# Kernel tuning notes

Hardware: AMD Instinct MI355X
Metric: run time of the kernel (lower is better)

## Reference

```python
"""Hybrid YOCO-style decoder trunk: stick-breaking self-attention layers, then forgetting-attention layers that share one K/V.

Inputs:
  x    (BATCH, SEQ, D_MODEL) float32, the residual stream
  mem  (BATCH, 256, D_MODEL) float32, fixed memory tokens
  plus learned parameters (see setup_inputs).
Output: (BATCH, SEQ, D_MODEL), the final-RMSNorm'd residual stream after DEPTH layers.

Layers 0..N_A-1 (mixer A) use causal stick-breaking attention (8 heads) plus 4 memory
cross-attention heads. After the last A layer (including its MLP), one shared RMSNorm and
projection produce K, V and per-head forget gates. Every later layer (mixer B) runs FoX
forgetting attention (8 heads) with its own queries against that shared K/V, plus 4 memory
cross-attention heads. In every layer the head-group outputs are concatenated and passed
through one output projection, followed by a squared-ReLU MLP. All sub-layers are
pre-RMSNorm with plain residual adds, and one final RMSNorm is applied at the end.
Causal self-attention is evaluated in 128-query blocks; query blocks are grouped into
spans of GROUP_Q positions, and each span only reads the key prefix it can see.
"""
import math
import jax, jax.numpy as jnp
from jax import lax

D_MODEL = 1024
BATCH = 2
SEQ = 16384
DEPTH = 4

HEAD_DIM = 64
N_MIX_HEADS = 8
N_MEM_HEADS = 4
MIX_WIDTH = N_MIX_HEADS * HEAD_DIM
MEM_WIDTH = N_MEM_HEADS * HEAD_DIM
MERGED_WIDTH = MIX_WIDTH + MEM_WIDTH
N_MEM = 256
D_FF = 4 * D_MODEL
BLOCK_Q = 128
GROUP_Q = 1024
N_A = DEPTH // 2
N_B = DEPTH - N_A
W_IN_A = 3 * MIX_WIDTH + MEM_WIDTH
W_IN_B = MIX_WIDTH + MEM_WIDTH
W_KV_SHARED = 2 * MIX_WIDTH + N_MIX_HEADS
EPS = 1e-6
NEG_INF = -1e30
FORGET_BIAS_INIT = 2.0


def rms_norm(x, g):
    xf = x.astype(jnp.float32)
    y = xf * lax.rsqrt(jnp.mean(xf * xf, axis=-1, keepdims=True) + EPS) * g.astype(jnp.float32)
    return y.astype(x.dtype)


def split_heads(t, n_heads):
    b, s, _ = t.shape
    return t.reshape(b, s, n_heads, HEAD_DIM).transpose(0, 2, 1, 3)


def merge_heads(t):
    b, h, s, d = t.shape
    return t.transpose(0, 2, 1, 3).reshape(b, s, h * d)


def to_blocks(t):
    b, h, s = t.shape[:3]
    t = t.reshape((b, h, s // BLOCK_Q, BLOCK_Q) + t.shape[3:])
    return jnp.moveaxis(t, 2, 0)


def from_blocks(t):
    nb, b, h, blk, d = t.shape
    return jnp.moveaxis(t, 0, 2).reshape(b, h, nb * blk, d)


def causal_sweep(block_fn, q_side, kv_side):
    """Apply block_fn(*q_block_args, t0, *kv_prefix) over 128-query blocks.
    q_side: arrays (B, H, S, ...) split per query block; kv_side: arrays (B, H, S, ...)
    sliced to the key prefix visible to each GROUP_Q query span."""
    s_len = q_side[0].shape[2]
    outs = []
    for g0 in range(0, s_len, GROUP_Q):
        g1 = min(g0 + GROUP_Q, s_len)
        kv_g = tuple(t[:, :, :g1] for t in kv_side)
        q_blocks = tuple(to_blocks(t[:, :, g0:g1]) for t in q_side)
        starts = g0 + jnp.arange((g1 - g0) // BLOCK_Q) * BLOCK_Q

        def body(args, kv_g=kv_g):
            return block_fn(*args, *kv_g)

        outs.append(from_blocks(lax.map(body, q_blocks + (starts,))))
    return jnp.concatenate(outs, axis=2)


def _stick_breaking_block(q_blk, t0, k, v):
    scale = 1.0 / math.sqrt(HEAD_DIM)
    z = jnp.einsum('bhqd,bhkd->bhqk', q_blk, k).astype(jnp.float32) * scale
    key_pos = jnp.arange(k.shape[2])
    t_pos = t0 + jnp.arange(BLOCK_Q)
    mask = key_pos[None, :] < t_pos[:, None]
    log_one_minus = jnp.where(mask, jax.nn.log_sigmoid(-z), 0.0)
    between = lax.cumsum(log_one_minus, axis=3, reverse=True) - log_one_minus
    w = jnp.where(mask, jnp.exp(jax.nn.log_sigmoid(z) + between), 0.0)
    return jnp.einsum('bhqk,bhkd->bhqd', w.astype(v.dtype), v)


def stick_breaking_attention(q, k, v):
    """q, k, v: (B, H, S, d). o_t = sum_{s<t} beta_ts * prod_{s<j<t} (1 - beta_tj) * v_s."""
    return causal_sweep(_stick_breaking_block, (q,), (k, v))


def _forgetting_block(q_blk, c_blk, t0, k, v, c_k):
    scale = 1.0 / math.sqrt(HEAD_DIM)
    z = jnp.einsum('bhqd,bhkd->bhqk', q_blk, k).astype(jnp.float32) * scale
    z = z + c_blk[..., :, None] - c_k[:, :, None, :]
    key_pos = jnp.arange(k.shape[2])
    t_pos = t0 + jnp.arange(BLOCK_Q)
    mask = key_pos[None, :] <= t_pos[:, None]
    p = jax.nn.softmax(jnp.where(mask, z, NEG_INF), axis=-1)
    return jnp.einsum('bhqk,bhkd->bhqd', p.astype(v.dtype), v)


def forgetting_attention(q, k, v, log_f_cum):
    """q, k, v: (B, H, S, d); log_f_cum: (B, H, S) float32 inclusive cumsum of log f.
    logit[t,s] = q_t.k_s/sqrt(d) + (c_t - c_s) for s <= t; softmax over s."""
    return causal_sweep(_forgetting_block, (q, log_f_cum), (k, v, log_f_cum))


def memory_attention(q_mem, mem_k, mem_v):
    """q_mem: (B, S, Hm, d); mem_k, mem_v: (B, M, Hm, d) -> (B, S, Hm*d)."""
    scale = 1.0 / math.sqrt(HEAD_DIM)
    s = jnp.einsum('bshd,bmhd->bhsm', q_mem, mem_k).astype(jnp.float32) * scale
    p = jax.nn.softmax(s, axis=-1)
    o = jnp.einsum('bhsm,bmhd->bshd', p.astype(mem_v.dtype), mem_v)
    b, sl = q_mem.shape[:2]
    return o.reshape(b, sl, MEM_WIDTH)


def squared_relu_mlp(x, w1, w2):
    h = jnp.square(jax.nn.relu(x @ w1))
    return h @ w2


def setup_inputs(seed: int = 0) -> dict:
    key = jax.random.key(seed)
    ks = jax.random.split(key, 16)
    f32 = jnp.float32
    nrm = lambda k, shape, s: (jax.random.normal(k, shape, f32) * s).astype(f32)
    x = jax.random.normal(ks[0], (BATCH, SEQ, D_MODEL), f32)
    mem = jax.random.normal(ks[1], (BATCH, N_MEM, D_MODEL), f32)
    norm1_g = 1.0 + nrm(ks[2], (DEPTH, D_MODEL), 0.02)
    w_in_a = nrm(ks[3], (N_A, D_MODEL, W_IN_A), D_MODEL ** -0.5)
    w_in_b = nrm(ks[4], (N_B, D_MODEL, W_IN_B), D_MODEL ** -0.5)
    w_mem_kv = nrm(ks[5], (DEPTH, D_MODEL, 2 * MEM_WIDTH), D_MODEL ** -0.5)
    mem_norm_g = 1.0 + nrm(ks[6], (DEPTH, D_MODEL), 0.02)
    w_o = nrm(ks[7], (DEPTH, MERGED_WIDTH, D_MODEL), MERGED_WIDTH ** -0.5)
    norm2_g = 1.0 + nrm(ks[8], (DEPTH, D_MODEL), 0.02)
    w_mlp1 = nrm(ks[9], (DEPTH, D_MODEL, D_FF), D_MODEL ** -0.5)
    w_mlp2 = nrm(ks[10], (DEPTH, D_FF, D_MODEL), D_FF ** -0.5)
    kv_norm_g = 1.0 + nrm(ks[11], (D_MODEL,), 0.02)
    w_kv_shared = nrm(ks[12], (D_MODEL, W_KV_SHARED), D_MODEL ** -0.5)
    b_f = FORGET_BIAS_INIT + nrm(ks[13], (N_MIX_HEADS,), 0.1)
    final_norm_g = 1.0 + nrm(ks[14], (D_MODEL,), 0.02)
    return {"x": x, "mem": mem, "norm1_g": norm1_g, "w_in_a": w_in_a, "w_in_b": w_in_b,
            "w_mem_kv": w_mem_kv, "mem_norm_g": mem_norm_g, "w_o": w_o, "norm2_g": norm2_g,
            "w_mlp1": w_mlp1, "w_mlp2": w_mlp2, "kv_norm_g": kv_norm_g,
            "w_kv_shared": w_kv_shared, "b_f": b_f, "final_norm_g": final_norm_g}


def reference(x, mem, norm1_g, w_in_a, w_in_b, w_mem_kv, mem_norm_g, w_o, norm2_g,
              w_mlp1, w_mlp2, kv_norm_g, w_kv_shared, b_f, final_norm_g):
    b, s_len, _ = x.shape
    m_len = mem.shape[1]
    h = x
    k_sh = v_sh = log_f_cum = None
    for l in range(DEPTH):
        if l == N_A:
            hs = rms_norm(h, kv_norm_g)
            kvf = hs @ w_kv_shared
            k_sh = split_heads(kvf[..., :MIX_WIDTH], N_MIX_HEADS)
            v_sh = split_heads(kvf[..., MIX_WIDTH:2 * MIX_WIDTH], N_MIX_HEADS)
            f_logit = kvf[..., 2 * MIX_WIDTH:].astype(jnp.float32) + b_f.astype(jnp.float32)
            log_f_cum = jnp.moveaxis(lax.cumsum(jax.nn.log_sigmoid(f_logit), axis=1), 1, 2)

        hn = rms_norm(h, norm1_g[l])
        mkv = rms_norm(mem, mem_norm_g[l]) @ w_mem_kv[l]
        mem_k = mkv[..., :MEM_WIDTH].reshape(b, m_len, N_MEM_HEADS, HEAD_DIM)
        mem_v = mkv[..., MEM_WIDTH:].reshape(b, m_len, N_MEM_HEADS, HEAD_DIM)

        if l < N_A:
            proj = hn @ w_in_a[l]
            q = split_heads(proj[..., :MIX_WIDTH], N_MIX_HEADS)
            k = split_heads(proj[..., MIX_WIDTH:2 * MIX_WIDTH], N_MIX_HEADS)
            v = split_heads(proj[..., 2 * MIX_WIDTH:3 * MIX_WIDTH], N_MIX_HEADS)
            q_mem = proj[..., 3 * MIX_WIDTH:]
            mix = stick_breaking_attention(q, k, v)
        else:
            proj = hn @ w_in_b[l - N_A]
            q = split_heads(proj[..., :MIX_WIDTH], N_MIX_HEADS)
            q_mem = proj[..., MIX_WIDTH:]
            mix = forgetting_attention(q, k_sh, v_sh, log_f_cum)

        mem_out = memory_attention(q_mem.reshape(b, s_len, N_MEM_HEADS, HEAD_DIM), mem_k, mem_v)
        merged = jnp.concatenate([merge_heads(mix), mem_out], axis=-1)
        h = h + merged @ w_o[l]
        h = h + squared_relu_mlp(rms_norm(h, norm2_g[l]), w_mlp1[l], w_mlp2[l])
    return rms_norm(h, final_norm_g)
```

## Files before the change

### kernel.hip

```cpp
#include <hip/hip_runtime.h>
#include <hip/hip_cooperative_groups.h>
#include <cstdio>
#include <cstdint>
namespace cg = cooperative_groups;
namespace pg8 {
#define PG8_LAS __attribute__((address_space(3)))
typedef unsigned short bf16_t;
typedef short bf16x8 __attribute__((ext_vector_type(8)));
typedef float f32x4 __attribute__((ext_vector_type(4)));
typedef unsigned u32x4 __attribute__((ext_vector_type(4)));
constexpr int BM = 256, BK = 64, HALF = 128, HTB = HALF * BK * 2  , STAGE_BYTES = 8 * HTB, NXCD = 8, WGM = 8;

__host__ __device__ __forceinline__ int lds_byte(int r, int c) { const int st = (r >> 4) * 2 + (c >> 5), rr = r & 15, cc = c & 31, ob = rr * 64 + cc * 2; return st * 1024 + (ob ^ (((ob >> 9) & 1) << 5)); }
__host__ __device__ __forceinline__ void stage_rc(int b, int& R, int& C) { const int st = b / 1024, sb = b % 1024, swz = sb ^ (((sb >> 9) & 1) << 5); R = (st >> 1) * 16 + swz / 64; C = (st & 1) * 32 + (swz % 64) / 2; }
__host__ __device__ __forceinline__ int perm32(int rho) { const int n = rho >> 4, i = rho & 15; return 8 * (i >> 2) + 4 * n + (i & 3); }

struct Unit { int pm, pn; };
struct Gemm { const bf16_t* A; const bf16_t* Bt; int M, N, K; };

struct StaticOrder {
    int nM, nN, nwg, G, c;
    __host__ __device__ void init(int M, int N, int G_, int c_) { nM = M / BM; nN = N / BM; nwg = nM * nN; G = G_; c = c_; }
    __host__ __device__ bool next(int i, Unit& u) const {
        const long L = (long)i * G + c; if (L >= nwg) return false;
// ... 34 lines not shown
                } else {
                    bf16_t* rowp = base + (size_t)row * ld + col0;
#pragma unroll
                    for (int bj = 0; bj < 2; ++bj) {
                        f32x4 v0 = acc[ai][bj][m][0] * rs, v1 = acc[ai][bj][m][1] * rs;
                        if (act) {
#pragma unroll
                            for (int j = 0; j < 4; ++j) { const float a = fmaxf(v0[j], 0.f), b = fmaxf(v1[j], 0.f); v0[j] = a * a; v1[j] = b * b; }
                        }
                        u32x4 w; w.x = cvt_pk_bf16(v0[0], v0[1]); w.y = cvt_pk_bf16(v0[2], v0[3]); w.z = cvt_pk_bf16(v1[0], v1[1]); w.w = cvt_pk_bf16(v1[2], v1[3]);
                        *(PG8_GAS u32x4*)(rowp + bj * HALF) = w;
                    }
                }
            }
    }
};
__device__ __forceinline__ float bf_lo(unsigned w) { return __uint_as_float(w << 16); }
__device__ __forceinline__ float bf_hi(unsigned w) { return __uint_as_float(w & 0xffff0000u); }
struct EpiRes {
    static constexpr bool PERM = false, AFTER_DRAIN = false;
    bf16_t* hb; float* ss; PG8_LAS float* red;
    __device__ __forceinline__ void operator()(const f32x4 (&acc)[2][2][4][2], const Unit& u, int wr, int wc, int fr, int fq) const {
        const int col0 = u.pn * BM + wc * 32 + 4 * fq;
#pragma unroll
        for (int ai = 0; ai < 2; ++ai) {
            u32x2 b[4][2][2];
#pragma unroll
            for (int m = 0; m < 4; ++m) {
                const size_t off = (size_t)(u.pm * BM + ai * HALF + wr * 64 + m * 16 + fr) * 1024 + col0;
#pragma unroll
                for (int bj = 0; bj < 2; ++bj)
#pragma unroll
                    for (int n = 0; n < 2; ++n) b[m][bj][n] = *(const PG8_GAS u32x2*)(hb + off + bj * HALF + n * 16);
            }
#pragma unroll
            for (int m = 0; m < 4; ++m) {
                const int rt = ai * HALF + wr * 64 + m * 16 + fr; const size_t off = (size_t)(u.pm * BM + rt) * 1024 + col0; float q = 0.f;
#pragma unroll
                for (int bj = 0; bj < 2; ++bj)
#pragma unroll
                    for (int n = 0; n < 2; ++n) {
                        const f32x4 a = acc[ai][bj][m][n]; const u32x2 bb = b[m][bj][n];
                        u32x2 w; w.x = cvt_pk_bf16(bf_lo(bb.x) + a[0], bf_hi(bb.x) + a[1]); w.y = cvt_pk_bf16(bf_lo(bb.y) + a[2], bf_hi(bb.y) + a[3]);
                        *(PG8_GAS u32x2*)(hb + off + bj * HALF + n * 16) = w;
                        const float o0 = bf_lo(w.x), o1 = bf_hi(w.x), o2 = bf_lo(w.y), o3 = bf_hi(w.y);
                        q += (o0 * o0 + o1 * o1) + (o2 * o2 + o3 * o3);
                    }
                q += __shfl_xor(q, 16); q += __shfl_xor(q, 32);
                if (fq == 0) red[rt * 4 + wc] = q;
            }
            asm volatile("" ::: "memory");
        }
        asm volatile("s_waitcnt lgkmcnt(0)" ::: "memory"); __builtin_amdgcn_s_barrier(); asm volatile("" ::: "memory");
        const int t = threadIdx.x;
        if (t < 256) { const f32x4 v = *(const PG8_LAS f32x4*)(red + t * 4); *(PG8_GAS float*)(ss + (size_t)(u.pm * BM + t) * 4 + u.pn) = (v[0] + v[1]) + (v[2] + v[3]); }
    }
};
template <class Epi, class Sched, bool ALIGN_EPI = false, bool SP2 = false>
__device__ __forceinline__ void gemm_phase(PG8_LAS unsigned char* lds, const Gemm g, const Sched& S, const Epi& E) {
    int tid_l = threadIdx.x; asm volatile("" : "+v"(tid_l));
    const int tid = tid_l, wid = __builtin_amdgcn_readfirstlane(tid >> 6), lane = tid & 63, wr = wid >> 2, wc = wid & 3, fr = lane & 15, fq = lane >> 4;
    const int K = g.K, nt = K / BK;
    unsigned voffA[2], voffB[2];
#pragma unroll
    for (int i = 0; i < 2; ++i) { int R, C; stage_rc(tid * 16 + i * 8192, R, C); const int Rb = Epi::PERM ? ((R & ~31) + perm32(R & 31)) : R;
        voffA[i] = (unsigned)(R * K + C) * 2u; voffB[i] = (unsigned)(Rb * K + C) * 2u; }
    const size_t kstep = (size_t)(BK * 2);
    const size_t hstep = (size_t)HALF * K * 2;
    const size_t tstep = 2 * hstep;
    const unsigned ldsw = (unsigned)wid * 1024u;
    const int aoff = lds_byte(wr * 64 + fr, fq * 8), boff = lds_byte(wc * 32 + fr, fq * 8);
#define PG8_SA(b, h) (((b) * 2 + (h)) * HTB)
#define PG8_SB(b, h) ((4 + (b) * 2 + (h)) * HTB)
#define PG8_STAGE(bufoff, gbase, voff) do { _Pragma("unroll") for (int _i = 0; _i < 2; ++_i) \
        __builtin_amdgcn_global_load_lds((const unsigned*)((const char*)(gbase) + (voff)[_i]), (PG8_LAS unsigned*)(lds + (bufoff) + ldsw + _i * 8192), 16, 0, 0); } while (0)
#define PG8_LDA(dst, b, h) do { _Pragma("unroll") for (int m = 0; m < 4; ++m) _Pragma("unroll") for (int k = 0; k < 2; ++k) dst[m][k] = *(const PG8_LAS bf16x8*)(lds + PG8_SA(b, h) + aoff + m * 2048 + k * 1024); } while (0)
#define PG8_LDB(dst, b, h) do { _Pragma("unroll") for (int n = 0; n < 2; ++n) _Pragma("unroll") for (int k = 0; k < 2; ++k) dst[n][k] = *(const PG8_LAS bf16x8*)(lds + PG8_SB(b, h) + boff + n * 2048 + k * 1024); } while (0)
#define PG8_MMA(ai, bj, At, Bt) do { __builtin_amdgcn_s_setprio(1); _Pragma("unroll") for (int m = 0; m < 4; ++m) _Pragma("unroll") for (int n = 0; n < 2; ++n) _Pragma("unroll") for (int k = 0; k < 2; ++k) \
        acc[ai][bj][m][n] = __builtin_amdgcn_mfma_f32_16x16x32_bf16(Bt[n][k], At[m][k], acc[ai][bj][m][n], 0, 0, 0); __builtin_amdgcn_s_setprio(0); } while (0)
#define PG8_WAIT_V(n) asm volatile("s_waitcnt vmcnt(" #n ")" ::: "memory")
#define PG8_WAIT_L(n) asm volatile("s_waitcnt lgkmcnt(" #n ")" ::: "memory")
#define PG8_BAR __builtin_amdgcn_s_barrier()
#define PG8_SCHED __builtin_amdgcn_sched_barrier(0)
    Unit cur, nxt; int ui = 0;
    if (!S.next(0, cur)) return;
    f32x4 acc[2][2][4][2];
#pragma unroll
    for (int a = 0; a < 2; ++a)
#pragma unroll
        for (int b = 0; b < 2; ++b)
#pragma unroll
            for (int m = 0; m < 4; ++m)
#pragma unroll
                for (int n = 0; n < 2; ++n) acc[a][b][m][n] = (f32x4){0.f, 0.f, 0.f, 0.f};
    bf16x8 At[4][2], B0[2][2], B1[2][2];
    const char* cA = (const char*)g.A + (size_t)cur.pm * tstep; const char* cB = (const char*)g.Bt + (size_t)cur.pn * tstep;
    S.a_ready(cur);
    if constexpr (SP2) {
        PG8_STAGE(PG8_SB(0, 0), cB, voffB); PG8_STAGE(PG8_SB(0, 1), cB + hstep, voffB); PG8_STAGE(PG8_SA(0, 0), cA, voffA); PG8_STAGE(PG8_SA(0, 1), cA + hstep, voffA);
        if (wr == 1) PG8_BAR;
        PG8_WAIT_V(2); PG8_BAR;
        PG8_STAGE(PG8_SB(1, 0), cB + kstep, voffB); PG8_STAGE(PG8_SA(1, 0), cA + kstep, voffA); PG8_STAGE(PG8_SB(1, 1), cB + hstep + kstep, voffB);
        PG8_WAIT_V(6); PG8_BAR;
    } else {
        PG8_STAGE(PG8_SB(0, 0), cB, voffB); PG8_STAGE(PG8_SA(0, 0), cA, voffA); PG8_STAGE(PG8_SB(0, 1), cB + hstep, voffB); PG8_STAGE(PG8_SA(0, 1), cA + hstep, voffA);
        if (wr == 1) PG8_BAR;
        PG8_WAIT_V(4); PG8_BAR;
// ... 37 lines not shown
            PG8_WAIT_V(6); PG8_BAR; PG8_MMA(1, 1, At, B1); PG8_BAR;
            }
        }
        if constexpr (ALIGN_EPI) { if (wr == 0) PG8_BAR; }
        if constexpr (!Epi::AFTER_DRAIN) { E(acc, cur, wr, wc, fr, fq); S.done(cur); }
        if (!has_next) break;
#pragma unroll
        for (int a = 0; a < 2; ++a)
#pragma unroll
            for (int b = 0; b < 2; ++b)
#pragma unroll
                for (int m = 0; m < 4; ++m)
#pragma unroll
                    for (int n = 0; n < 2; ++n) acc[a][b][m][n] = (f32x4){0.f, 0.f, 0.f, 0.f};
        cur = nxt; cA = nA; cB = nB; ++ui;
        if constexpr (ALIGN_EPI) { if (wr == 1) PG8_BAR; }
    }
    PG8_WAIT_V(0);
    if constexpr (!ALIGN_EPI) { if (wr == 0) PG8_BAR; }
    PG8_BAR;
    if constexpr (Epi::AFTER_DRAIN) { E.fused(acc, cur, wr, wc, fr, fq, lds, wid, lane); S.done(cur); }
#undef PG8_SA
#undef PG8_SB
#undef PG8_STAGE
#undef PG8_LDA
#undef PG8_LDB
#undef PG8_MMA
#undef PG8_WAIT_V
#undef PG8_WAIT_L
#undef PG8_BAR
#undef PG8_SCHED
}
}
constexpr int D_MODEL = 1024, NBATCH = 2, SEQ = 16384, MROWS = NBATCH * SEQ, DFF = 4096, NMEM = 256, MEMROWS = NBATCH * NMEM;
constexpr int NTHREADS = 512, NWAVES = 8;
#define LAS __attribute__((address_space(3)))
#define GAS __attribute__((address_space(1)))
typedef pg8::bf16_t bf16_t;
typedef pg8::bf16x8 bf16x8;
typedef float f32x4 __attribute__((ext_vector_type(4)));
typedef float f32x16 __attribute__((ext_vector_type(16)));
typedef unsigned u32x4 __attribute__((ext_vector_type(4)));
typedef unsigned u32x2 __attribute__((ext_vector_type(2)));
typedef short s16x4 __attribute__((ext_vector_type(4)));
typedef float f32x2_t __attribute__((ext_vector_type(2)));
typedef __bf16 bf16x2_t __attribute__((ext_vector_type(2)));
#define LDS_WAIT() asm volatile("s_waitcnt lgkmcnt(0)" ::: "memory")

constexpr size_t MiB = 1u << 20;
constexpr size_t WS_CTL = 0, CTL_ZERO_BYTES = 65536;
constexpr size_t WS_SS = 1 * MiB;
constexpr size_t WS_C = 3 * MiB;
constexpr size_t WS_MEMB = 4 * MiB;
constexpr size_t WS_MEMKV = 5 * MiB;
constexpr size_t WS_SSM = 7 * MiB;
constexpr size_t WS_TOT = 7 * MiB + 65536;
constexpr size_t WS_WINA = 8 * MiB;
constexpr size_t WS_WCAT = 15 * MiB;
constexpr size_t WS_WINB1 = 19 * MiB;
constexpr size_t WS_WMEM = 21 * MiB;
constexpr size_t WS_WO = 25 * MiB;
constexpr size_t WS_W1 = 31 * MiB;
constexpr size_t WS_W2 = 63 * MiB;
constexpr size_t WS_HB = 96 * MiB;
constexpr size_t WS_KSH = 160 * MiB, WS_VSH = 192 * MiB;
constexpr size_t WS_A = 224 * MiB;
constexpr size_t WS_MERGED = WS_A + 112 * MiB;
constexpr size_t WS_END = 480 * MiB;
constexpr int CW_KMAX = 16;
constexpr int CW_BAR = 4096;
constexpr int LDS_BYTES = 147456, MISC_OFF = 131072 + 320;

namespace att {
constexpr int KP = 144, VP = 192, KBUF = 64 * KP, VBUF = 64 * VP, CBUF = 256, BUFSZ = KBUF + VBUF + CBUF, FLAG_OFF = 2 * BUFSZ;
constexpr float LOG2E = 1.4426950408889634f;
__device__ __forceinline__ unsigned cvtpk(float lo, float hi) { f32x2_t v = {lo, hi}; bf16x2_t b = __builtin_convertvector(v, bf16x2_t); return __builtin_bit_cast(unsigned, b); }
__device__ __forceinline__ float bf2f(short s) { return __uint_as_float(((unsigned)(unsigned short)s) << 16); }
typedef short v4i16_t __attribute__((ext_vector_type(4)));
__device__ __forceinline__ s16x4 vtr(const LAS unsigned char* p) { return __builtin_bit_cast(s16x4, __builtin_amdgcn_ds_read_tr16_b64_v4i16((LAS v4i16_t*)p)); }

template <int MODE, bool MASKED>
__device__ __forceinline__ void attn_tile(const LAS unsigned char* B, const bf16x8 (&qf)[4], f32x16& o0, f32x16& o1, float& R, float& mrun, float& lrun, bool& wdone,
                                          int s0, int tw, int trow, int hi, unsigned kro, unsigned vro, float qkb, float ct2) {
    f32x16 p0 = {0}, p1 = {0};
#pragma unroll
    for (int c = 0; c < 4; ++c) {
        const bf16x8 a0 = *(const LAS bf16x8*)(B + kro + c * 32);
        const bf16x8 a1 = *(const LAS bf16x8*)(B + kro + 32 * KP + c * 32);
        p0 = __builtin_amdgcn_mfma_f32_32x32x16_bf16(a0, qf[c], p0, 0, 0, 0);
        p1 = __builtin_amdgcn_mfma_f32_32x32x16_bf16(a1, qf[c], p1, 0, 0, 0);
    }
    s16x4 vf0[8], vf1[8];
#pragma unroll
    for (int kd = 0; kd < 8; ++kd) { vf0[kd] = vtr(B + vro + (16 * (kd >> 1)) * VP + 64 * (kd & 1)); vf1[kd] = vtr(B + vro + (16 * (kd >> 1) + 4) * VP + 64 * (kd & 1)); }
    float x[32];
    constexpr bool masked = MASKED;
    const int kb0 = s0 + 8 * hi;
    if (MODE == 0) {
        float om[32];
#pragma unroll
        for (int e = 0; e < 32; ++e) {
            const float ex = __builtin_amdgcn_exp2f((e < 16 ? p0[e & 15] : p1[e & 15]) * LOG2E);
            om[e] = __builtin_amdgcn_rcpf(1.0f + ex); x[e] = 1.0f - om[e];
        }
        if (masked) {
#pragma unroll
            for (int e = 0; e < 32; ++e) if (kb0 + 16 * (e >> 3) + (e & 7) >= trow) { om[e] = 1.0f; x[e] = 0.f; }
        }
        float tot[4], pt[4], off[4];
#pragma unroll
        for (int k = 0; k < 4; ++k) tot[k] = ((om[8 * k] * om[8 * k + 1]) * (om[8 * k + 2] * om[8 * k + 3])) * ((om[8 * k + 4] * om[8 * k + 5]) * (om[8 * k + 6] * om[8 * k + 7]));
#pragma unroll
        for (int k = 0; k < 4; ++k) pt[k] = __shfl_xor(tot[k], 32);
        float suf = R;
#pragma unroll
        for (int k = 3; k >= 0; --k) { off[k] = hi ? suf : suf * pt[k]; suf *= tot[k] * pt[k]; }
        R = suf;
#pragma unroll
        for (int k = 0; k < 4; ++k) {
            float r = off[k];
#pragma unroll
            for (int j = 7; j >= 0; --j) { x[8 * k + j] *= r; r *= om[8 * k + j]; }
        }
        wdone = __all(R < 1e-37f) != 0;
    } else {
        if (MODE == 1) {
#pragma unroll
            for (int k = 0; k < 4; ++k) {
                const LAS f32x4* cp4 = (const LAS f32x4*)(B + KBUF + VBUF + (16 * k + 8 * hi) * 4);
                const f32x4 ca = cp4[0], cb = cp4[1];
#pragma unroll
                for (int j = 0; j < 8; ++j) { const int e = 8 * k + j; x[e] = (e < 16 ? p0[e & 15] : p1[e & 15]) * LOG2E + (ct2 - (j < 4 ? ca[j & 3] : cb[j & 3])); }
            }
            if (masked) {
#pragma unroll
                for (int e = 0; e < 32; ++e) if (kb0 + 16 * (e >> 3) + (e & 7) > trow) x[e] = -1e30f;
            }
        } else {
#pragma unroll
            for (int e = 0; e < 32; ++e) x[e] = (e < 16 ? p0[e & 15] : p1[e & 15]) * LOG2E;
        }
        float mx = x[0];
#pragma unroll
        for (int e = 1; e < 32; ++e) mx = fmaxf(mx, x[e]);
        mx = fmaxf(mx, __shfl_xor(mx, 32));
        const float mnew = fmaxf(mrun, mx), sc = __builtin_amdgcn_exp2f(mrun - mnew);
        mrun = mnew;
        float rs = 0.f;
#pragma unroll
        for (int e = 0; e < 32; ++e) { x[e] = __builtin_amdgcn_exp2f(x[e] - mnew); rs += x[e]; }
        rs += __shfl_xor(rs, 32);
        lrun = lrun * sc + rs;
#pragma unroll
        for (int r = 0; r < 16; ++r) { o0[r] *= sc; o1[r] *= sc; }
        if (MODE == 1) {
            const float c0 = *(const LAS float*)(B + KBUF + VBUF);
            wdone = __all((qkb + (ct2 - c0) - mrun) < -50.f) != 0;
        }
    }
#pragma unroll
    for (int k = 0; k < 4; ++k) {
        u32x4 pw; pw.x = cvtpk(x[8 * k], x[8 * k + 1]); pw.y = cvtpk(x[8 * k + 2], x[8 * k + 3]); pw.z = cvtpk(x[8 * k + 4], x[8 * k + 5]); pw.w = cvtpk(x[8 * k + 6], x[8 * k + 7]);
        const bf16x8 pf = __builtin_bit_cast(bf16x8, pw);
#pragma unroll
        for (int db = 0; db < 2; ++db) {
            const s16x4 lo = vf0[2 * k + db], h4 = vf1[2 * k + db];
            const bf16x8 vf = {lo[0], lo[1], lo[2], lo[3], h4[0], h4[1], h4[2], h4[3]};
            if (db == 0) o0 = __builtin_amdgcn_mfma_f32_32x32x16_bf16(vf, pf, o0, 0, 0, 0);
            else o1 = __builtin_amdgcn_mfma_f32_32x32x16_bf16(vf, pf, o1, 0, 0, 0);
        }
    }
}

template <int MODE>
__device__ __forceinline__ void attn_unit(LAS unsigned char* lds, const bf16_t* Qp, int ldq, const bf16_t* Kp, int ldk, const bf16_t* Vp, int ldv, bf16_t* Op, int ldo,
                                          const float* cq, const float* ck, float kmax2, int q0, int itile0) {
    int tid_l = threadIdx.x; asm volatile("" : "+v"(tid_l));
    const int tid = tid_l, lane = tid & 63, wid = __builtin_amdgcn_readfirstlane(tid >> 6), r32 = lane & 31, hi = lane >> 5;
    const int tw = q0 + 32 * wid, trow = tw + r32;
    bf16x8 qf[4];
    { const bf16_t* qrow = Qp + (size_t)(32 * wid + r32) * ldq + 8 * hi;
#pragma unroll
      for (int c = 0; c < 4; ++c) qf[c] = *(const GAS bf16x8*)(qrow + 16 * c); }
    float qkb = 0.f, ct2 = 0.f;
    if (MODE == 1) {
        float s = 0.f;
#pragma unroll
        for (int c = 0; c < 4; ++c)
#pragma unroll
            for (int j = 0; j < 8; ++j) { const float v = bf2f(qf[c][j]); s += v * v; }
        s += __shfl_xor(s, 32);
        qkb = sqrtf(s) * kmax2 * 1.001f + 1e-3f;
        ct2 = *(const GAS float*)(cq + (size_t)(32 * wid + r32) * 8) * LOG2E;
    }
    const int srow = tid >> 3, sch = tid & 7;
    const bf16_t* kg = Kp + (size_t)srow * ldk + sch * 8; const bf16_t* vg = Vp + (size_t)srow * ldv + sch * 8;
    const unsigned kwo = srow * KP + sch * 16, vwo = KBUF + srow * VP + sch * 16;
    u32x4 krA, vrA, krB, vrB; float crA = 0.f, crB = 0.f;
#define ATT_LOAD(S, i) do { kr##S = *(const GAS u32x4*)(kg + (size_t)(i) * 64 * ldk); vr##S = *(const GAS u32x4*)(vg + (size_t)(i) * 64 * ldv); if (MODE == 1) cr##S = *(const GAS float*)(ck + (size_t)((i) * 64 + (tid & 63)) * 8) * LOG2E; } while (0)
#define ATT_STORE(S, b) do { *(LAS u32x4*)(lds + (b) * BUFSZ + kwo) = kr##S; *(LAS u32x4*)(lds + (b) * BUFSZ + vwo) = vr##S; if (MODE == 1 && tid < 64) *(LAS float*)(lds + (b) * BUFSZ + KBUF + VBUF + tid * 4) = cr##S; } while (0)
    f32x16 o0 = {0}, o1 = {0};
    float R = 1.f, mrun = -1e30f, lrun = 0.f;
    bool wdone = false;
    const int krow = (r32 & 0x13) | ((r32 & 4) << 1) | ((r32 & 8) >> 1);
    const unsigned kro = krow * KP + hi * 16;
    const unsigned vro = KBUF + (8 * hi + ((lane & 15) >> 2)) * VP + (16 * ((lane >> 4) & 1) + 4 * (lane & 3)) * 2;
    int i = itile0, cur = 0;
    ATT_LOAD(A, i); ATT_LOAD(B, (i > 0 ? i - 1 : 0));
    ATT_STORE(A, 0);
    asm volatile("s_waitcnt lgkmcnt(0)" ::: "memory"); __builtin_amdgcn_s_barrier(); asm volatile("" ::: "memory");
#define ATT_HALF(LS, SS) { \
        ATT_LOAD(LS, (i > 1 ? i - 2 : 0)); \
        if (!wdone && (MODE == 2 || 64 * i <= tw)) { \
            if (MODE != 2 && 64 * i + 64 > tw) attn_tile<MODE, true>(lds + cur * BUFSZ, qf, o0, o1, R, mrun, lrun, wdone, 64 * i, tw, trow, hi, kro, vro, qkb, ct2); \
            else attn_tile<MODE, false>(lds + cur * BUFSZ, qf, o0, o1, R, mrun, lrun, wdone, 64 * i, tw, trow, hi, kro, vro, qkb, ct2); } \
        if (i > 0) ATT_STORE(SS, cur ^ 1); \
        if (lane == 0) *(volatile LAS unsigned*)(lds + FLAG_OFF + (cur * 8 + wid) * 4) = wdone ? 0u : 1u; \
        asm volatile("s_waitcnt lgkmcnt(0)" ::: "memory"); __builtin_amdgcn_s_barrier(); asm volatile("" ::: "memory");     \
        if (i == 0) break; \
        { const LAS u32x4* fp = (const LAS u32x4*)(lds + FLAG_OFF + cur * 32); const u32x4 fa = fp[0], fb = fp[1]; \
          if (((fa.x | fa.y) | (fa.z | fa.w) | (fb.x | fb.y) | (fb.z | fb.w)) == 0u) break; } \
        --i; cur ^= 1; }
    for (;;) { ATT_HALF(A, B) ATT_HALF(B, A) }
#undef ATT_HALF
#undef ATT_LOAD
#undef ATT_STORE
    float inv = 1.f;
    if (MODE != 0) inv = 1.0f / lrun;
    bf16_t* orow = Op + (size_t)(32 * wid + r32) * ldo + 4 * hi;
#pragma unroll
    for (int g = 0; g < 4; ++g) {
        u32x2 w0; w0.x = cvtpk(o0[4 * g] * inv, o0[4 * g + 1] * inv); w0.y = cvtpk(o0[4 * g + 2] * inv, o0[4 * g + 3] * inv);
        u32x2 w1; w1.x = cvtpk(o1[4 * g] * inv, o1[4 * g + 1] * inv); w1.y = cvtpk(o1[4 * g + 2] * inv, o1[4 * g + 3] * inv);
        *(GAS u32x2*)(orow + 8 * g) = w0; *(GAS u32x2*)(orow + 32 + 8 * g) = w1;
    }
}
}

#define RLX_AGENT __ATOMIC_RELAXED, __HIP_MEMORY_SCOPE_AGENT
#define XB_TMO      128
#define XB_XCNT(j)  (256  + 64 * (j))
#define XB_XSUB(j)  (1280 + 64 * (j))
#define XB_XGEN(j)  (2304 + 64 * (j))
#define XB_TOP      3328
#define XB_TOPGEN   3392
#define XCD_BAR_WORDS 3456
#define XB_SPIN_CAP (1u << 18)

__device__ __forceinline__ unsigned xb_ld(unsigned* p)              { return __hip_atomic_load(p, __ATOMIC_RELAXED, __HIP_MEMORY_SCOPE_AGENT); }
__device__ __forceinline__ unsigned xb_add(unsigned* p, unsigned v) { return __hip_atomic_fetch_add(p, v, __ATOMIC_RELAXED, __HIP_MEMORY_SCOPE_AGENT); }
__device__ __forceinline__ unsigned xb_xcc_id() { return (unsigned)__builtin_amdgcn_s_getreg((3 << 11) | 20) & 0xFu; }
#define XB_SPIN(cond, bar) do { unsigned _sp = 0; while (cond) { __builtin_amdgcn_s_sleep(1); \
    if ((++_sp & 255u) == 0u) { if (xb_ld(&(bar)[XB_TMO])) break; if (_sp > XB_SPIN_CAP) { atomicAdd(&(bar)[XB_TMO], 1u); break; } } } } while (0)

struct XcdBarrier {
    unsigned* bar; unsigned x;
    volatile LAS unsigned* st;
};

__device__ __forceinline__ XcdBarrier xcd_barrier_post(unsigned* bar, volatile LAS unsigned* st) {
    XcdBarrier b; b.bar = bar; b.x = xb_xcc_id(); b.st = st;
    if (threadIdx.x == 0) (void)xb_add(&bar[XB_XCNT(b.x)], 1u);
    return b;
}
__device__ __forceinline__ void xcd_barrier_complete(unsigned* bar, unsigned x, unsigned& nloc, unsigned& nx) {
    const unsigned G = gridDim.x * gridDim.y * gridDim.z;
    unsigned sum, cnt, mine, sp = 0u;
    for (;;) {
        sum = 0u; cnt = 0u; mine = 0u;
#pragma unroll
        for (unsigned j = 0; j < 16; ++j) { const unsigned c = xb_ld(&bar[XB_XCNT(j)]); sum += c; cnt += (c > 0u) ? 1u : 0u; mine = (j == x) ? c : mine; }
        if (sum == G) break;
        __builtin_amdgcn_s_sleep(1);
        if ((++sp & 255u) == 0u) { if (xb_ld(&bar[XB_TMO])) break; if (sp > XB_SPIN_CAP) { atomicAdd(&bar[XB_TMO], 1u); break; } }
    }
    nloc = mine > 0u ? mine : 1u; nx = cnt > 0u ? cnt : 1u;
}
// ... 88 lines not shown
#define g_cbuf WSP(float, WS_C)
#define g_ssm WSP(float, WS_SSM)
#define g_totb WSP(float, WS_TOT)
#define g_memb WSP(bf16_t, WS_MEMB)
#define g_memkv WSP(bf16_t, WS_MEMKV)
#define g_Wina WSP(bf16_t, WS_WINA)
#define g_Wcat WSP(bf16_t, WS_WCAT)
#define g_Winb1 WSP(bf16_t, WS_WINB1)
#define g_Wmem WSP(bf16_t, WS_WMEM)
#define g_Wo WSP(bf16_t, WS_WO)
#define g_W1 WSP(bf16_t, WS_W1)
#define g_W2 WSP(bf16_t, WS_W2)
#define g_hb WSP(bf16_t, WS_HB)
#define g_Ksh WSP(bf16_t, WS_KSH)
#define g_Vsh WSP(bf16_t, WS_VSH)
#define g_proj WSP(bf16_t, WS_A)
#define g_merged WSP(bf16_t, WS_MERGED)
#define g_hidden WSP(bf16_t, WS_A)
#define g_hout (P.out)

    {
        unsigned char* ws = P.ws;
        const int tid = threadIdx.x, lane = tid & 63, wave = __builtin_amdgcn_readfirstlane(tid >> 6);
        LAS float* scr = (LAS float*)(lds + wave * 16384);
        const int gw = bx * NWAVES + wave, NGW = G * NWAVES;
        for (int mi = 0; mi < 21; ++mi) {
            const float* W; const float* g = nullptr; bf16_t* WT; int K = 1024, N, s_lo = 0, s_hi = 0x7fffffff;
            if (mi < 2) { W = P.in[3] + (size_t)mi * 1024 * 1792; N = 1792; g = P.in[2] + mi * 1024; WT = g_Wina + (size_t)mi * 1792 * 1024; s_lo = 512; s_hi = 1536; }
            else if (mi == 2) { W = P.in[4]; N = 768; g = P.in[2] + 2 * 1024; WT = g_Wcat; s_lo = 768; }
            else if (mi == 3) { W = P.in[12]; N = 1032; g = P.in[11]; WT = g_Wcat + (size_t)768 * 1024; }
            else if (mi == 4) { W = P.in[4] + (size_t)1024 * 768; N = 768; g = P.in[2] + 3 * 1024; WT = g_Winb1; s_lo = 768; }
            else if (mi < 9) { const int l = mi - 5; W = P.in[5] + (size_t)l * 1024 * 512; N = 512; g = P.in[6] + l * 1024; WT = g_Wmem + (size_t)l * 512 * 1024; }
            else if (mi < 13) { const int l = mi - 9; W = P.in[7] + (size_t)l * 768 * 1024; K = 768; N = 1024; WT = g_Wo + (size_t)l * 1024 * 768; }
            else if (mi < 17) { const int l = mi - 13; W = P.in[9] + (size_t)l * 1024 * 4096; N = 4096; g = P.in[8] + l * 1024; WT = g_W1 + (size_t)l * 4096 * 1024; }
            else { const int l = mi - 17; W = P.in[10] + (size_t)l * 4096 * 1024; K = 4096; N = 1024; WT = g_W2 + (size_t)l * 1024 * 4096; }
            const int nitems = (K / 64) * ((N + 31) / 32);
            for (int it = gw; it < nitems; it += NGW) conv_item(W, K, N, g, WT, s_lo, s_hi, scr, it, lane);
        }
        { u32x4* z = (u32x4*)(g_Wcat + (size_t)1800 * 1024); const int nz = 248 * 1024 * 2 / 16; const u32x4 zero = {0u, 0u, 0u, 0u};
          for (int e = gw * 64 + lane; e < nz; e += NGW * 64) z[e] = zero; }
        for (int m = 2 * gw; m < MROWS; m += 2 * NGW) rows2_to_bf16(P.in[0] + (size_t)m * 1024, g_hb + (size_t)m * 1024, g_ss + (size_t)m * 4, lane);
        for (int m = 2 * gw; m < MEMROWS; m += 2 * NGW) rows2_to_bf16(P.in[1] + (size_t)m * 1024, g_memb + (size_t)m * 1024, g_ssm + (size_t)m * 4, lane);
    }
    grid.sync();

    for (int l = 0; l < 4; ++l) {
        for (int sub = 0; sub < 5; ++sub) {
            unsigned char* ws = P.ws; asm volatile("" : "+s"(ws));
            int tid = threadIdx.x; asm volatile("" : "+v"(tid)); const int lane = tid & 63;
            switch (sub) {
            case 0: case 3: {
                for (int pass = (l == 0 && sub == 0) ? 0 : 1; pass < 2; ++pass) {
                    pg8::Gemm g; pg8::EpiProj E; E.ss = g_ss; E.act = 0; E.cat = 0; E.Ksh = g_Ksh; E.Vsh = g_Vsh; E.flog = g_cbuf; int cidx = bx;
                    if (pass == 0) { g.A = g_memb; g.Bt = g_Wmem; g.M = MEMROWS; g.N = 2048; g.K = 1024; E.ss = g_ssm; E.O = g_memkv; E.ldc = 2048; cidx = (bx + G / 2) % G; }
                    else if (sub == 3) { g.A = g_hb; g.Bt = g_W1 + (size_t)l * 4096 * 1024; g.M = MROWS; g.N = DFF; g.K = 1024; E.O = g_hidden; E.ldc = DFF; E.act = 1; }
                    else if (l < 2) { g.A = g_hb; g.Bt = g_Wina + (size_t)l * 1792 * 1024; g.M = MROWS; g.N = 1792; g.K = 1024; E.O = g_proj; E.ldc = 1792; }
                    else if (l == 2) { g.A = g_hb; g.Bt = g_Wcat; g.M = MROWS; g.N = 2048; g.K = 1024; E.O = g_proj; E.ldc = 768; E.cat = 1; }
                    else { g.A = g_hb; g.Bt = g_Winb1; g.M = MROWS; g.N = 768; g.K = 1024; E.O = g_proj; E.ldc = 768; }
                    pg8::StaticOrder S; S.init(g.M, g.N, G, cidx);
                    pg8::gemm_phase<pg8::EpiProj, pg8::StaticOrder, true, true>(lds, g, S, E);
                }
            } break;
            case 1: {
                if (l == 2) {
                    LAS float* sb = (LAS float*)lds;
                    for (int ch = bx; ch < MROWS / 128; ch += G) {
                        const int r0 = ch * 128;
                        for (int e = tid; e < 1024; e += NTHREADS) {
                            const float f = g_cbuf[(size_t)r0 * 8 + e] + P.in[13][e & 7];
                            sb[e] = -(fmaxf(-f, 0.f) + log1pf(expf(-fabsf(f))));
                        }
                        __syncthreads();
                        if (tid < 8) { float a = 0.f; for (int r = 0; r < 128; ++r) { a += sb[r * 8 + tid]; sb[r * 8 + tid] = a; } g_totb[ch * 8 + tid] = a; }
                        __syncthreads();
                        for (int e = tid; e < 1024; e += NTHREADS) g_cbuf[(size_t)r0 * 8 + e] = sb[e];
                        float mx = 0.f;
                        for (int e = tid; e < 1024; e += NTHREADS) {
                            const bf16x8* kp = (const bf16x8*)(g_Ksh + (size_t)(r0 + (e >> 3)) * 512 + (e & 7) * 64); float s = 0.f;
#pragma unroll
                            for (int c = 0; c < 8; ++c) { const bf16x8 v = kp[c];
#pragma unroll
                                for (int j = 0; j < 8; ++j) { const float f = att::bf2f(v[j]); s += f * f; } }
                            mx = fmaxf(mx, s);
                        }
                        mx = fmaxf(mx, __shfl_xor(mx, 8)); mx = fmaxf(mx, __shfl_xor(mx, 16)); mx = fmaxf(mx, __shfl_xor(mx, 32));
                        if (lane < 8) atomicMax(g_ctl + CW_KMAX + (r0 >> 14) * 8 + lane, __float_as_uint(mx));
                        __syncthreads();
                    }
                    xcd_barrier(xbar);
                    for (int ch = bx; ch < MROWS / 128; ch += G) {
                        const int r0 = ch * 128, c0 = ch & ~127;
                        {
                          const int hd8 = tid & 7, j = tid >> 3; float a = 0.f;
                          if (c0 + j < ch) a += *(const GAS float*)(g_totb + (size_t)(c0 + j) * 8 + hd8);
                          if (c0 + 64 + j < ch) a += *(const GAS float*)(g_totb + (size_t)(c0 + 64 + j) * 8 + hd8);
                          a += __shfl_xor(a, 8); a += __shfl_xor(a, 16); a += __shfl_xor(a, 32);
                          if (lane < 8) sb[16 + (tid >> 6) * 8 + lane] = a;
                          __syncthreads();
                          if (tid < 8) { float s = 0.f;
#pragma unroll
                              for (int w = 0; w < 8; ++w) s += sb[16 + w * 8 + tid];
                              sb[tid] = s; }
                        }
                        __syncthreads();
                        for (int e = tid; e < 1024; e += NTHREADS) g_cbuf[(size_t)r0 * 8 + e] += sb[e & 7];
                        __syncthreads();
                    }
                    xcd_barrier(xbar);
                }
                const int ldp = (l < 2) ? 1792 : 768;
                for (int u = bx; u < 1536; u += G) {
                    if (u < 1024) {
                        const int cu = u & 255, kk = u >> 8, bh = (cu & 7) * 2 + (cu >> 7), qb = ((cu >> 3) & 15) * 4 + kk, hd = bh & 7, b = bh >> 3, q0 = 256 * qb;     const size_t rq = (size_t)b * SEQ + q0, rk = (size_t)b * SEQ;
                        if (l < 2) att::attn_unit<0>(lds, g_proj + rq * 1792 + hd * 64, 1792, g_proj + rk * 1792 + 512 + hd * 64, 1792, g_proj + rk * 1792 + 1024 + hd * 64, 1792,
                                                     g_merged + rq * 768 + hd * 64, 768, nullptr, nullptr, 0.f, q0, (q0 >> 6) + 3);
                        else { const float kmax2 = sqrtf(__uint_as_float(g_ctl[CW_KMAX + b * 8 + hd])) * att::LOG2E;
                               att::attn_unit<1>(lds, g_proj + rq * 768 + hd * 64, 768, g_Ksh + rk * 512 + hd * 64, 512, g_Vsh + rk * 512 + hd * 64, 512,
                                                 g_merged + rq * 768 + hd * 64, 768, g_cbuf + rq * 8 + hd, g_cbuf + rk * 8 + hd, kmax2, q0, (q0 >> 6) + 3); }
                    } else {
                        const int u2 = u - 1024, rb = u2 & 127, hm = u2 >> 7; const size_t rq = (size_t)rb * 256; const int b = (int)(rq >> 14);
                        const bf16_t* qp = g_proj + rq * ldp + ((l < 2) ? 1536 : 512) + hm * 64;
                        const bf16_t* kp = g_memkv + (size_t)(b * NMEM) * 2048 + l * 512 + hm * 64;
                        att::attn_unit<2>(lds, qp, ldp, kp, 2048, kp + 256, 2048, g_merged + rq * 768 + 512 + hm * 64, 768, nullptr, nullptr, 0.f, 0, 3);
                    }
                }
            } break;
            default: {
                pg8::Gemm g; g.M = MROWS; g.N = 1024;
                if (sub == 2) { g.A = g_merged; g.Bt = g_Wo + (size_t)l * 1024 * 768; g.K = 768; } else { g.A = g_hidden; g.Bt = g_W2 + (size_t)l * 1024 * 4096; g.K = DFF; }
                pg8::EpiRes E; E.hb = g_hb; E.ss = g_ss; E.red = (LAS float*)(lds + 131072 + 1024);
                pg8::StaticOrder S; S.init(g.M, g.N, G, bx);
                pg8::gemm_phase<pg8::EpiRes, pg8::StaticOrder, true, true>(lds, g, S, E);
            } break;
            }
            xcd_barrier(xbar);
        }
    }
    {
        unsigned char* ws = P.ws; asm volatile("" : "+s"(ws));
        int tid_l = threadIdx.x; asm volatile("" : "+v"(tid_l));
        const int tid = tid_l, lane = tid & 63, wave = __builtin_amdgcn_readfirstlane(tid >> 6);
        const int gw = bx * NWAVES + wave, NGW = G * NWAVES;
        const f32x4* gp = (const f32x4*)P.in[14] + lane;
        f32x4 gv[4];
#pragma unroll
        for (int j = 0; j < 4; ++j) gv[j] = gp[64 * j];
        for (int m = gw; m < MROWS; m += NGW) {
            float s = (lane < 4) ? *(const GAS float*)(g_ss + (size_t)m * 4 + lane) : 0.f;
            s = wave_sum(s);
            const float rs = 1.0f / sqrtf(s * (1.0f / 1024.0f) + pg8::RMS_EPS);
            const GAS u32x2* hr = (const GAS u32x2*)(g_hb + (size_t)m * 1024) + lane;
            GAS f32x4* xr = (GAS f32x4*)(g_hout + (size_t)m * 1024) + lane;
#pragma unroll
            for (int j = 0; j < 4; ++j) { const u32x2 w = hr[64 * j]; const f32x4 v = {pg8::bf_lo(w.x), pg8::bf_hi(w.x), pg8::bf_lo(w.y), pg8::bf_hi(w.y)}; xr[64 * j] = v * rs * gv[j]; }
        }
    }
}

extern "C" void kernel_launch(void* const* d_in, const int* in_sizes, int n_in, void* d_out, int out_size, void* d_ws, size_t ws_size, hipStream_t stream) {
    static int grid = 0;
    if (grid == 0) {
        if (n_in != 15 || in_sizes[0] != MROWS * D_MODEL || out_size != MROWS * D_MODEL || ws_size < WS_END) {
            fprintf(stderr, "kernel_launch: unexpected shapes / workspace (n_in %d, in0 %d, out %d, ws %zu < %zu); nothing launched\n", n_in, n_in > 0 ? in_sizes[0] : -1, out_size, ws_size, (size_t)WS_END);
            grid = -1; return;
        }
        int dev = 0, cus = 0, per_cu = 0;
        if (hipGetDevice(&dev) != hipSuccess || hipDeviceGetAttribute(&cus, hipDeviceAttributeMultiprocessorCount, dev) != hipSuccess) { fprintf(stderr, "kernel_launch: device query failed\n"); grid = -1; return; }
        if (hipFuncSetAttribute((const void*)yoco_fwd, hipFuncAttributeMaxDynamicSharedMemorySize, LDS_BYTES) != hipSuccess) { fprintf(stderr, "kernel_launch: hipFuncSetAttribute failed\n"); grid = -1; return; }
        if (hipOccupancyMaxActiveBlocksPerMultiprocessor(&per_cu, (const void*)yoco_fwd, NTHREADS, LDS_BYTES) != hipSuccess || per_cu < 1) { fprintf(stderr, "kernel_launch: occupancy query says %d\n", per_cu); per_cu = 1; }
        (void)hipGetLastError();
        grid = cus * 1;
    }
    if (grid < 0) return;
    (void)hipMemsetAsync((char*)d_ws + WS_CTL, 0, CTL_ZERO_BYTES, stream);
    Params p{};
    for (int i = 0; i < 15; ++i) p.in[i] = (const float*)d_in[i];
    p.out = (float*)d_out; p.ws = (unsigned char*)d_ws;
// ... 5 lines not shown
```

Before: 3.411 ms.

## Split attention workgroup into two independent 4-wave groups with LDS group barriers

Attention work units now cover 128 queries instead of 256. Each 512-thread workgroup is split into two 256-thread groups, each with its own LDS buffers and its own LDS-atomic barrier, so the two halves run different units independently instead of syncing on a full workgroup barrier. K/V tile loading is single-buffered in registers with two rows per thread. Memory K/V gets a padded leading dimension at a new workspace offset, likely to avoid channel or bank conflicts. The stick-breaking early-exit threshold is loosened from 1e-37 to 1e-12, which skips more tiles but slightly changes numerics.

```diff
diff --git a/kernel.hip b/kernel.hip
--- a/kernel.hip
+++ b/kernel.hip
@@ -110,7 +110,7 @@
             asm volatile("" ::: "memory");
         }
         asm volatile("s_waitcnt lgkmcnt(0)" ::: "memory"); __builtin_amdgcn_s_barrier(); asm volatile("" ::: "memory");
-        const int t = threadIdx.x;
+        int t = threadIdx.x; asm volatile("" : "+v"(t));
         if (t < 256) { const f32x4 v = *(const PG8_LAS f32x4*)(red + t * 4); *(PG8_GAS float*)(ss + (size_t)(u.pm * BM + t) * 4 + u.pn) = (v[0] + v[1]) + (v[2] + v[3]); }
     }
 };
@@ -254,7 +254,8 @@
 constexpr size_t WS_SS = 1 * MiB;
 constexpr size_t WS_C = 3 * MiB;
 constexpr size_t WS_MEMB = 4 * MiB;
-constexpr size_t WS_MEMKV = 5 * MiB;
+constexpr size_t WS_MEMKV = 480 * MiB;
+constexpr int MEMKV_LD = 2112;
 constexpr size_t WS_SSM = 7 * MiB;
 constexpr size_t WS_TOT = 7 * MiB + 65536;
 constexpr size_t WS_WINA = 8 * MiB;
@@ -268,7 +269,7 @@
 constexpr size_t WS_KSH = 160 * MiB, WS_VSH = 192 * MiB;
 constexpr size_t WS_A = 224 * MiB;
 constexpr size_t WS_MERGED = WS_A + 112 * MiB;
-constexpr size_t WS_END = 480 * MiB;
+constexpr size_t WS_END = 484 * MiB;
 constexpr int CW_KMAX = 16;
 constexpr int CW_BAR = 4096;
 constexpr int LDS_BYTES = 147456, MISC_OFF = 131072 + 320;
@@ -324,7 +325,7 @@
 #pragma unroll
             for (int j = 7; j >= 0; --j) { x[8 * k + j] *= r; r *= om[8 * k + j]; }
         }
-        wdone = __all(R < 1e-37f) != 0;
+        wdone = __all(R < 1e-12f) != 0;
     } else {
         if (MODE == 1) {
 #pragma unroll
@@ -374,11 +375,16 @@
     }
 }
 
+#define ATT_GROUP_BAR() do { asm volatile("s_waitcnt lgkmcnt(0)" ::: "memory"); ++gen; \
+        if (lane == 0) (void)__hip_atomic_fetch_add(gbar, 1u, __ATOMIC_RELAXED, __HIP_MEMORY_SCOPE_WORKGROUP); \
+        while ((unsigned)__builtin_amdgcn_readfirstlane((int)*(volatile LAS unsigned*)gbar) < 4u * gen) __builtin_amdgcn_s_sleep(1); \
+        asm volatile("" ::: "memory"); } while (0)
+constexpr int GSZ = 45056;
 template <int MODE>
-__device__ __forceinline__ void attn_unit(LAS unsigned char* lds, const bf16_t* Qp, int ldq, const bf16_t* Kp, int ldk, const bf16_t* Vp, int ldv, bf16_t* Op, int ldo,
+__device__ __forceinline__ void attn_unit(LAS unsigned char* lds, LAS unsigned* gbar, unsigned& gen, const bf16_t* Qp, int ldq, const bf16_t* Kp, int ldk, const bf16_t* Vp, int ldv, bf16_t* Op, int ldo,
                                           const float* cq, const float* ck, float kmax2, int q0, int itile0) {
     int tid_l = threadIdx.x; asm volatile("" : "+v"(tid_l));
-    const int tid = tid_l, lane = tid & 63, wid = __builtin_amdgcn_readfirstlane(tid >> 6), r32 = lane & 31, hi = lane >> 5;
+    const int tid = tid_l & 255, lane = tid & 63, wid = __builtin_amdgcn_readfirstlane(tid >> 6), r32 = lane & 31, hi = lane >> 5;
     const int tw = q0 + 32 * wid, trow = tw + r32;
     bf16x8 qf[4];
     { const bf16_t* qrow = Qp + (size_t)(32 * wid + r32) * ldq + 8 * hi;
@@ -398,9 +404,13 @@
     const int srow = tid >> 3, sch = tid & 7;
     const bf16_t* kg = Kp + (size_t)srow * ldk + sch * 8; const bf16_t* vg = Vp + (size_t)srow * ldv + sch * 8;
     const unsigned kwo = srow * KP + sch * 16, vwo = KBUF + srow * VP + sch * 16;
-    u32x4 krA, vrA, krB, vrB; float crA = 0.f, crB = 0.f;
-#define ATT_LOAD(S, i) do { kr##S = *(const GAS u32x4*)(kg + (size_t)(i) * 64 * ldk); vr##S = *(const GAS u32x4*)(vg + (size_t)(i) * 64 * ldv); if (MODE == 1) cr##S = *(const GAS float*)(ck + (size_t)((i) * 64 + (tid & 63)) * 8) * LOG2E; } while (0)
-#define ATT_STORE(S, b) do { *(LAS u32x4*)(lds + (b) * BUFSZ + kwo) = kr##S; *(LAS u32x4*)(lds + (b) * BUFSZ + vwo) = vr##S; if (MODE == 1 && tid < 64) *(LAS float*)(lds + (b) * BUFSZ + KBUF + VBUF + tid * 4) = cr##S; } while (0)
+    u32x4 kr0, kr1, vr0, vr1; float cr = 0.f;
+#define ATT_LOAD(i) do { kr0 = *(const GAS u32x4*)(kg + (size_t)(i) * 64 * ldk); kr1 = *(const GAS u32x4*)(kg + (size_t)((i) * 64 + 32) * ldk); \
+        vr0 = *(const GAS u32x4*)(vg + (size_t)(i) * 64 * ldv); vr1 = *(const GAS u32x4*)(vg + (size_t)((i) * 64 + 32) * ldv); \
+        if (MODE == 1) cr = *(const GAS float*)(ck + (size_t)((i) * 64 + (tid & 63)) * 8) * LOG2E; } while (0)
+#define ATT_STORE(b) do { *(LAS u32x4*)(lds + (b) * BUFSZ + kwo) = kr0; *(LAS u32x4*)(lds + (b) * BUFSZ + kwo + 32 * KP) = kr1; \
+        *(LAS u32x4*)(lds + (b) * BUFSZ + vwo) = vr0; *(LAS u32x4*)(lds + (b) * BUFSZ + vwo + 32 * VP) = vr1; \
+        if (MODE == 1 && tid < 64) *(LAS float*)(lds + (b) * BUFSZ + KBUF + VBUF + tid * 4) = cr; } while (0)
     f32x16 o0 = {0}, o1 = {0};
     float R = 1.f, mrun = -1e30f, lrun = 0.f;
     bool wdone = false;
@@ -408,23 +418,21 @@
     const unsigned kro = krow * KP + hi * 16;
     const unsigned vro = KBUF + (8 * hi + ((lane & 15) >> 2)) * VP + (16 * ((lane >> 4) & 1) + 4 * (lane & 3)) * 2;
     int i = itile0, cur = 0;
-    ATT_LOAD(A, i); ATT_LOAD(B, (i > 0 ? i - 1 : 0));
-    ATT_STORE(A, 0);
-    asm volatile("s_waitcnt lgkmcnt(0)" ::: "memory"); __builtin_amdgcn_s_barrier(); asm volatile("" ::: "memory");
-#define ATT_HALF(LS, SS) { \
-        ATT_LOAD(LS, (i > 1 ? i - 2 : 0)); \
-        if (!wdone && (MODE == 2 || 64 * i <= tw)) { \
-            if (MODE != 2 && 64 * i + 64 > tw) attn_tile<MODE, true>(lds + cur * BUFSZ, qf, o0, o1, R, mrun, lrun, wdone, 64 * i, tw, trow, hi, kro, vro, qkb, ct2); \
-            else attn_tile<MODE, false>(lds + cur * BUFSZ, qf, o0, o1, R, mrun, lrun, wdone, 64 * i, tw, trow, hi, kro, vro, qkb, ct2); } \
-        if (i > 0) ATT_STORE(SS, cur ^ 1); \
-        if (lane == 0) *(volatile LAS unsigned*)(lds + FLAG_OFF + (cur * 8 + wid) * 4) = wdone ? 0u : 1u; \
-        asm volatile("s_waitcnt lgkmcnt(0)" ::: "memory"); __builtin_amdgcn_s_barrier(); asm volatile("" ::: "memory");     \
-        if (i == 0) break; \
-        { const LAS u32x4* fp = (const LAS u32x4*)(lds + FLAG_OFF + cur * 32); const u32x4 fa = fp[0], fb = fp[1]; \
-          if (((fa.x | fa.y) | (fa.z | fa.w) | (fb.x | fb.y) | (fb.z | fb.w)) == 0u) break; } \
-        --i; cur ^= 1; }
-    for (;;) { ATT_HALF(A, B) ATT_HALF(B, A) }
-#undef ATT_HALF
+    ATT_LOAD(i); ATT_STORE(0);
+    ATT_GROUP_BAR();
+    for (;;) {
+        ATT_LOAD((i > 0 ? i - 1 : 0));
+        if (!wdone && (MODE == 2 || 64 * i <= tw)) {
+            if (MODE != 2 && 64 * i + 64 > tw) attn_tile<MODE, true>(lds + cur * BUFSZ, qf, o0, o1, R, mrun, lrun, wdone, 64 * i, tw, trow, hi, kro, vro, qkb, ct2);
+            else attn_tile<MODE, false>(lds + cur * BUFSZ, qf, o0, o1, R, mrun, lrun, wdone, 64 * i, tw, trow, hi, kro, vro, qkb, ct2);
+        }
+        if (i > 0) ATT_STORE(cur ^ 1);
+        if (lane == 0) *(volatile LAS unsigned*)(lds + FLAG_OFF + (cur * 4 + wid) * 4) = wdone ? 0u : 1u;
+        ATT_GROUP_BAR();
+        if (i == 0) break;
+        { const u32x4 fa = *(const LAS u32x4*)(lds + FLAG_OFF + cur * 16); if (((fa.x | fa.y) | (fa.z | fa.w)) == 0u) break; }
+        --i; cur ^= 1;
+    }
 #undef ATT_LOAD
 #undef ATT_STORE
     float inv = 1.f;
@@ -619,7 +627,7 @@
             case 0: case 3: {
                 for (int pass = (l == 0 && sub == 0) ? 0 : 1; pass < 2; ++pass) {
                     pg8::Gemm g; pg8::EpiProj E; E.ss = g_ss; E.act = 0; E.cat = 0; E.Ksh = g_Ksh; E.Vsh = g_Vsh; E.flog = g_cbuf; int cidx = bx;
-                    if (pass == 0) { g.A = g_memb; g.Bt = g_Wmem; g.M = MEMROWS; g.N = 2048; g.K = 1024; E.ss = g_ssm; E.O = g_memkv; E.ldc = 2048; cidx = (bx + G / 2) % G; }
+                    if (pass == 0) { g.A = g_memb; g.Bt = g_Wmem; g.M = MEMROWS; g.N = 2048; g.K = 1024; E.ss = g_ssm; E.O = g_memkv; E.ldc = MEMKV_LD; cidx = (bx + G / 2) % G; }
                     else if (sub == 3) { g.A = g_hb; g.Bt = g_W1 + (size_t)l * 4096 * 1024; g.M = MROWS; g.N = DFF; g.K = 1024; E.O = g_hidden; E.ldc = DFF; E.act = 1; }
                     else if (l < 2) { g.A = g_hb; g.Bt = g_Wina + (size_t)l * 1792 * 1024; g.M = MROWS; g.N = 1792; g.K = 1024; E.O = g_proj; E.ldc = 1792; }
                     else if (l == 2) { g.A = g_hb; g.Bt = g_Wcat; g.M = MROWS; g.N = 2048; g.K = 1024; E.O = g_proj; E.ldc = 768; E.cat = 1; }
@@ -675,21 +683,30 @@
                     }
                     xcd_barrier(xbar);
                 }
-                const int ldp = (l < 2) ? 1792 : 768;
-                for (int u = bx; u < 1536; u += G) {
-                    if (u < 1024) {
-                        const int cu = u & 255, kk = u >> 8, bh = (cu & 7) * 2 + (cu >> 7), qb = ((cu >> 3) & 15) * 4 + kk, hd = bh & 7, b = bh >> 3, q0 = 256 * qb;     const size_t rq = (size_t)b * SEQ + q0, rk = (size_t)b * SEQ;
-                        if (l < 2) att::attn_unit<0>(lds, g_proj + rq * 1792 + hd * 64, 1792, g_proj + rk * 1792 + 512 + hd * 64, 1792, g_proj + rk * 1792 + 1024 + hd * 64, 1792,
-                                                     g_merged + rq * 768 + hd * 64, 768, nullptr, nullptr, 0.f, q0, (q0 >> 6) + 3);
-                        else { const float kmax2 = sqrtf(__uint_as_float(g_ctl[CW_KMAX + b * 8 + hd])) * att::LOG2E;
-                               att::attn_unit<1>(lds, g_proj + rq * 768 + hd * 64, 768, g_Ksh + rk * 512 + hd * 64, 512, g_Vsh + rk * 512 + hd * 64, 512,
-                                                 g_merged + rq * 768 + hd * 64, 768, g_cbuf + rq * 8 + hd, g_cbuf + rk * 8 + hd, kmax2, q0, (q0 >> 6) + 3); }
-                    } else {
-                        const int u2 = u - 1024, rb = u2 & 127, hm = u2 >> 7; const size_t rq = (size_t)rb * 256; const int b = (int)(rq >> 14);
-                        const bf16_t* qp = g_proj + rq * ldp + ((l < 2) ? 1536 : 512) + hm * 64;
-                        const bf16_t* kp = g_memkv + (size_t)(b * NMEM) * 2048 + l * 512 + hm * 64;
-                        att::attn_unit<2>(lds, qp, ldp, kp, 2048, kp + 256, 2048, g_merged + rq * 768 + 512 + hm * 64, 768, nullptr, nullptr, 0.f, 0, 3);
+                {
+                    const int ldp = (l < 2) ? 1792 : 768;
+                    const int grp = __builtin_amdgcn_readfirstlane(tid >> 8);
+                    LAS unsigned char* glds = lds + grp * att::GSZ;
+                    LAS unsigned* gbar = (LAS unsigned*)(lds + 131072 + 16) + grp;
+                    __syncthreads();
+                    unsigned gen = (unsigned)__builtin_amdgcn_readfirstlane((int)*(volatile LAS unsigned*)gbar) >> 2;
+                    for (int u = 2 * bx + grp; u < 3072; u += 2 * G) {
+                        if (u < 2048) {
+                            const int gq = u & 511, kk = u >> 9, cb = gq >> 1, bh = (cb & 7) * 2 + (cb >> 7), qb = (((cb >> 3) & 15) * 2 + (gq & 1)) * 4 + kk, hd = bh & 7, b = bh >> 3, q0 = 128 * qb;
+                            const size_t rq = (size_t)b * SEQ + q0, rk = (size_t)b * SEQ;
+                            if (l < 2) att::attn_unit<0>(glds, gbar, gen, g_proj + rq * 1792 + hd * 64, 1792, g_proj + rk * 1792 + 512 + hd * 64, 1792, g_proj + rk * 1792 + 1024 + hd * 64, 1792,
+                                                         g_merged + rq * 768 + hd * 64, 768, nullptr, nullptr, 0.f, q0, (q0 >> 6) + 1);
+                            else { const float kmax2 = sqrtf(__uint_as_float(g_ctl[CW_KMAX + b * 8 + hd])) * att::LOG2E;
+                                   att::attn_unit<1>(glds, gbar, gen, g_proj + rq * 768 + hd * 64, 768, g_Ksh + rk * 512 + hd * 64, 512, g_Vsh + rk * 512 + hd * 64, 512,
+                                                     g_merged + rq * 768 + hd * 64, 768, g_cbuf + rq * 8 + hd, g_cbuf + rk * 8 + hd, kmax2, q0, (q0 >> 6) + 1); }
+                        } else {
+                            const int u2 = u - 2048, rb = u2 & 255, hm = u2 >> 8; const size_t rq = (size_t)rb * 128; const int b = (int)(rq >> 14);
+                            const bf16_t* qp = g_proj + rq * ldp + ((l < 2) ? 1536 : 512) + hm * 64;
+                            const bf16_t* kp = g_memkv + (size_t)(b * NMEM) * MEMKV_LD + l * 512 + hm * 64;
+                            att::attn_unit<2>(glds, gbar, gen, qp, ldp, kp, MEMKV_LD, kp + 256, MEMKV_LD, g_merged + rq * 768 + 512 + hm * 64, 768, nullptr, nullptr, 0.f, 0, 3);
+                        }
                     }
+                    __syncthreads();
                 }
             } break;
             default: {
```

Measured after the change: 3.367 ms. No clear change (-1.3%).
